# Performance work log

Hardware: AMD Instinct MI355X
Metric: run time of the kernel (lower is better)

## Reference

```python
import math
import jax, jax.numpy as jnp
from jax import lax
import numpy as np

D_MODEL = 1024
BATCH = 8
SEQ = 4096
DEPTH = 2

GRID_W = 64
CTX_LEN = 256
D_FF = 2816
N_MOD = 9
EPS = 1e-6
NEG = -1e30

SSM_WIDTH = 384
SSM_GROUP = 16
SSM_GROUPS = SSM_WIDTH // SSM_GROUP
SSM_STATE = 64
DT_MIN = 1e-3
DT_MAX = 1e-1

HEAD_DIM = 64
GQA_HEADS = 8
GQA_KV_HEADS = 2
GQA_WIDTH = GQA_HEADS * HEAD_DIM
GQA_KV_WIDTH = GQA_KV_HEADS * HEAD_DIM
WINDOW = 128
Q_BLOCK = 128
ROPE_THETA = 10000.0

NA_HEADS = 8
NA_WIDTH = NA_HEADS * HEAD_DIM
NA_ROWS_MAX = 8
NA_COLS = 16

N_BRANCH = 3
IN_SPLITS = (SSM_WIDTH, GQA_WIDTH, GQA_KV_WIDTH, GQA_KV_WIDTH, NA_WIDTH, NA_WIDTH, NA_WIDTH, N_BRANCH * D_MODEL)
N_IN = SSM_WIDTH + GQA_WIDTH + 2 * GQA_KV_WIDTH + 3 * NA_WIDTH + N_BRANCH * D_MODEL


def rmsnorm(x, g):
    xf = x.astype(jnp.float32)
    y = xf * lax.rsqrt(jnp.mean(xf * xf, axis=-1, keepdims=True) + EPS)
    return (y * g.astype(jnp.float32)).astype(x.dtype)


def modulate(h, shift, scale):
    return h * (1.0 + scale) + shift


def swiglu(h, wg, wu, wd):
    return (jax.nn.silu(h @ wg) * (h @ wu)) @ wd


def split_in(z):
    offs = np.cumsum(IN_SPLITS)[:-1]
    return jnp.split(z, [int(o) for o in offs], axis=-1)


def to_heads(t, n):
    return t.reshape(t.shape[:2] + (n, HEAD_DIM))


def joint_softmax(parts, sink=None):
    sizes = [p.shape[-1] for p in parts]
    cols = list(parts)
    if sink is not None:
        cols.append(jnp.broadcast_to(sink, parts[0].shape[:-1] + (1,)))
    probs = jax.nn.softmax(jnp.concatenate(cols, axis=-1), axis=-1)
    offs = np.cumsum(sizes)
    return [probs[..., int(o) - s:int(o)] for o, s in zip(offs, sizes)]


def axial_rope_tables(n_tokens):
    t = jnp.arange(n_tokens)
    pos = jnp.stack([t // GRID_W, t % GRID_W], axis=-1).astype(jnp.float32)
    half = HEAD_DIM // 2
    inv = ROPE_THETA ** (-jnp.arange(0, half, 2, dtype=jnp.float32) / half)
    ang = pos[:, :, None] * inv
    return jnp.cos(ang), jnp.sin(ang)


def apply_axial_rope(x, cos, sin):
    b_, l_, h_, _ = x.shape
    xs = x.reshape(b_, l_, h_, 2, 2, HEAD_DIM // 4)
    x1, x2 = xs[..., 0, :], xs[..., 1, :]
    cs, sn = cos[None, :, None], sin[None, :, None]
    out = jnp.stack([x1 * cs - x2 * sn, x1 * sn + x2 * cs], axis=-2)
    return out.reshape(x.shape).astype(x.dtype)


def s5_discretize(a_re, a_im, log_dt, b_re, b_im):
    f32 = jnp.float32
    lam = lax.complex(a_re.astype(f32), a_im.astype(f32))
    dt = jnp.exp(log_dt.astype(f32))[:, None]
    lam_bar = jnp.exp(lam * dt)
    b = lax.complex(b_re.astype(f32), b_im.astype(f32))
    b_bar = ((lam_bar - 1.0) / lam)[..., None] * b
    return lam_bar, b_bar


def s5_scan(u, lam_bar, b_bar, s0):
    bu = lax.complex(jnp.einsum('blgi,gpi->blgp', u, b_bar.real),
                     jnp.einsum('blgi,gpi->blgp', u, b_bar.imag))
    if s0 is not None:
        bu = bu.at[:, 0].add(lam_bar * s0)
    a = jnp.broadcast_to(lam_bar, (1, u.shape[1]) + lam_bar.shape)

    def combine(left, right):
        a_l, b_l = left
        a_r, b_r = right
        return a_l * a_r, a_r * b_l + b_r

    _, states = lax.associative_scan(combine, (a, bu), axis=1)
    return states


def s5_readout(states, c_re, c_im):
    return (jnp.einsum('blgp,gip->blgi', states.real, c_re)
            - jnp.einsum('blgp,gip->blgi', states.imag, c_im))


def s5_mixer(u, uc, p, ctx_out):
    f32 = jnp.float32
    b_, l_, _ = u.shape
    n_c = uc.shape[1]
    ul = u.astype(f32).reshape(b_, l_, SSM_GROUPS, SSM_GROUP)
    ucg = uc.astype(f32).reshape(b_, n_c, SSM_GROUPS, SSM_GROUP)
    d = p['ssm_d'].astype(f32).reshape(SSM_GROUPS, SSM_GROUP)
    y = d * ul
    yc = d * ucg if ctx_out else None
    for direction in range(2):
        lam_bar, b_bar = s5_discretize(p['ssm_a_re'][direction], p['ssm_a_im'][direction],
                                       p['ssm_log_dt'][direction], p['ssm_b_re'][direction], p['ssm_b_im'][direction])
        c_re = p['ssm_c_re'][direction].astype(f32)
        c_im = p['ssm_c_im'][direction].astype(f32)
        rev = (lambda t: jnp.flip(t, axis=1)) if direction == 1 else (lambda t: t)
        st_c = s5_scan(rev(ucg), lam_bar, b_bar, None)
        st_l = s5_scan(rev(ul), lam_bar, b_bar, st_c[:, -1])
        y = y + rev(s5_readout(st_l, c_re, c_im))
        if ctx_out:
            yc = yc + rev(s5_readout(st_c, c_re, c_im))
    w_glu = p['ssm_w_glu']

    def glu(t):
        t = jax.nn.gelu(t.reshape(t.shape[:2] + (SSM_WIDTH,)))
        return (t * jax.nn.sigmoid(t @ w_glu)).astype(u.dtype)

    return glu(y), (glu(yc) if ctx_out else None)


def window_gqa_latent(q, k, v, kc, vc, sink):
    b_, l_, h_, dh = q.shape
    grp = h_ // GQA_KV_HEADS
    nb = l_ // Q_BLOCK
    span = Q_BLOCK + 2 * WINDOW
    scale = dh ** -0.5
    pad = ((0, 0), (WINDOW, WINDOW), (0, 0), (0, 0))
    kp, vp = jnp.pad(k, pad), jnp.pad(v, pad)
    qb = q.reshape(b_, nb, Q_BLOCK, GQA_KV_HEADS, grp, dh).transpose(1, 0, 2, 3, 4, 5)
    sink_l = sink.astype(jnp.float32).reshape(GQA_KV_HEADS, grp)[None, :, :, None, None]

    def block(args):
        i, qi = args
        start = i * Q_BLOCK
        kb = lax.dynamic_slice_in_dim(kp, start, span, axis=1)
        vb = lax.dynamic_slice_in_dim(vp, start, span, axis=1)
        qpos = start + jnp.arange(Q_BLOCK)
        kpos = start - WINDOW + jnp.arange(span)
        valid = ((jnp.abs(qpos[:, None] - kpos[None, :]) <= WINDOW)
                 & (kpos >= 0)[None, :] & (kpos < l_)[None, :])
        s_loc = jnp.einsum('bqkgd,bskd->bkgqs', qi, kb, preferred_element_type=jnp.float32) * scale
        s_loc = jnp.where(valid, s_loc, NEG)
        s_ctx = jnp.einsum('bqkgd,bckd->bkgqc', qi, kc, preferred_element_type=jnp.float32) * scale
        p_loc, p_ctx = joint_softmax([s_loc, s_ctx], sink_l)
        return (jnp.einsum('bkgqs,bskd->bqkgd', p_loc.astype(v.dtype), vb)
                + jnp.einsum('bkgqc,bckd->bqkgd', p_ctx.astype(v.dtype), vc))

    out = lax.map(block, (jnp.arange(nb), qb))
    return out.transpose(1, 0, 2, 3, 4, 5).reshape(b_, l_, h_ * dh)


def neighborhood_attn_latent(q, k, v, kc, vc, rpb):
    b_, l_, h_, dh = q.shape
    rows = l_ // GRID_W
    kh = min(NA_ROWS_MAX, rows)
    kw = NA_COLS
    scale = dh ** -0.5
    qg = q.reshape(b_, rows, GRID_W, h_, dh).transpose(1, 0, 2, 3, 4)
    kg = k.reshape(b_, rows, GRID_W, h_, dh)
    vg = v.reshape(b_, rows, GRID_W, h_, dh)
    cols = np.arange(GRID_W)
    col_start = np.clip(cols - kw // 2, 0, GRID_W - kw)
    col_idx = col_start[:, None] + np.arange(kw)[None, :]
    col_bias_idx = col_idx - cols[:, None] + (kw - 1)
    rpb_c = rpb.astype(jnp.float32)[:, :, col_bias_idx]

    def row_block(args):
        r, qr = args
        rs = jnp.clip(r - kh // 2, 0, rows - kh)
        kband = lax.dynamic_slice_in_dim(kg, rs, kh, axis=1)
        vband = lax.dynamic_slice_in_dim(vg, rs, kh, axis=1)
        k_nb = kband[:, :, col_idx]
        v_nb = vband[:, :, col_idx]
        row_bias_idx = rs + jnp.arange(kh) - r + (NA_ROWS_MAX - 1)
        bias = rpb_c[:, row_bias_idx].transpose(0, 2, 1, 3)
        s_loc = jnp.einsum('bchd,bicjhd->bhcij', qr, k_nb, preferred_element_type=jnp.float32) * scale + bias[None]
        s_loc = s_loc.reshape(b_, h_, GRID_W, kh * kw)
        s_ctx = jnp.einsum('bchd,bkhd->bhck', qr, kc, preferred_element_type=jnp.float32) * scale
        p_loc, p_ctx = joint_softmax([s_loc, s_ctx])
        p_loc = p_loc.reshape(b_, h_, GRID_W, kh, kw)
        return (jnp.einsum('bhcij,bicjhd->bchd', p_loc.astype(v.dtype), v_nb)
                + jnp.einsum('bhck,bkhd->bchd', p_ctx.astype(v.dtype), vc))

    out = lax.map(row_block, (jnp.arange(rows), qg))
    return out.transpose(1, 0, 2, 3, 4).reshape(b_, l_, h_ * dh)


def context_self_attn(q, k, v, sink):
    b_, n_c, h_, dh = q.shape
    hkv = k.shape[2]
    grp = h_ // hkv
    qg = q.reshape(b_, n_c, hkv, grp, dh)
    s = jnp.einsum('bqkgd,bckd->bkgqc', qg, k, preferred_element_type=jnp.float32) * dh ** -0.5
    sk = None if sink is None else sink.astype(jnp.float32).reshape(hkv, grp)[None, :, :, None, None]
    (pr,) = joint_softmax([s], sk)
    o = jnp.einsum('bkgqc,bckd->bqkgd', pr.astype(v.dtype), v)
    return o.reshape(b_, n_c, h_ * dh)


def merge_branches(y_ssm, y_gqa, y_na, gates, p):
    g_s, g_a, g_n = jnp.split(gates, N_BRANCH, axis=-1)
    m = (jax.nn.sigmoid(g_s) * (y_ssm @ p['w_p_ssm'])
         + jax.nn.sigmoid(g_a) * (y_gqa @ p['w_p_gqa'])
         + jax.nn.sigmoid(g_n) * (y_na @ p['w_p_na']))
    return m @ p['w_out']


def ffn_half(h_stream, m, gain, w):
    h = modulate(rmsnorm(h_stream, gain), m[0], m[1])
    return h_stream + 0.5 * m[2] * swiglu(h, *w)


def trunk_layer(x, xc, p, cos, sin, ctx_out):
    ml = jnp.split(p['mod_lat'], N_MOD, axis=-1)
    mc = jnp.split(p['mod_ctx'], N_MOD, axis=-1)
    g = p['norm_g']
    x = ffn_half(x, ml[0:3], g[0], p['ffn1'])
    xc = ffn_half(xc, mc[0:3], g[0], p['ffn1'])
    h = modulate(rmsnorm(x, g[1]), ml[3], ml[4])
    hc = modulate(rmsnorm(xc, g[1]), mc[3], mc[4])
    u, gq, gk, gv, nq, nk, nv, gates = split_in(h @ p['w_in'])
    uc, gqc, gkc, gvc, nqc, nkc, nvc, gates_c = split_in(hc @ p['w_in'])
    y_ssm, y_ssm_c = s5_mixer(u, uc, p, ctx_out)
    kc_a, vc_a = to_heads(gkc, GQA_KV_HEADS), to_heads(gvc, GQA_KV_HEADS)
    y_gqa = window_gqa_latent(apply_axial_rope(to_heads(gq, GQA_HEADS), cos, sin),
                              apply_axial_rope(to_heads(gk, GQA_KV_HEADS), cos, sin),
                              to_heads(gv, GQA_KV_HEADS), kc_a, vc_a, p['gqa_sink'])
    kc_n, vc_n = to_heads(nkc, NA_HEADS), to_heads(nvc, NA_HEADS)
    y_na = neighborhood_attn_latent(to_heads(nq, NA_HEADS), to_heads(nk, NA_HEADS), to_heads(nv, NA_HEADS),
                                    kc_n, vc_n, p['na_rpb'])
    x = x + ml[5] * merge_branches(y_ssm, y_gqa, y_na, gates, p)
    if ctx_out:
        y_gqa_c = context_self_attn(to_heads(gqc, GQA_HEADS), kc_a, vc_a, p['gqa_sink'])
        y_na_c = context_self_attn(to_heads(nqc, NA_HEADS), kc_n, vc_n, None)
        xc = xc + mc[5] * merge_branches(y_ssm_c, y_gqa_c, y_na_c, gates_c, p)
    x = ffn_half(x, ml[6:9], g[2], p['ffn2'])
# ... rest of the reference not shown
```

## Files before the change

### kernel.hip

```cpp
#include <hip/hip_runtime.h>
#include <hip/hip_cooperative_groups.h>
#include <cstdio>
#include <cstdint>
namespace cg = cooperative_groups;
namespace pg8 {
#define PG8_LAS __attribute__((address_space(3)))
typedef unsigned short bf16_t;
typedef short bf16x8 __attribute__((ext_vector_type(8)));
typedef float f32x4 __attribute__((ext_vector_type(4)));
typedef unsigned u32x4 __attribute__((ext_vector_type(4)));
constexpr int BM = 256, BK = 64, HALF = 128, HTB = HALF * BK * 2  , STAGE_BYTES = 8 * HTB, NXCD = 8, WGM = 4;

__host__ __device__ __forceinline__ int lds_byte(int r, int c) { const int st = (r >> 4) * 2 + (c >> 5), rr = r & 15, cc = c & 31, ob = rr * 64 + cc * 2; return st * 1024 + (ob ^ (((ob >> 9) & 1) << 5)); }
__host__ __device__ __forceinline__ void stage_rc(int b, int& R, int& C) { const int st = b / 1024, sb = b % 1024, swz = sb ^ (((sb >> 9) & 1) << 5); R = (st >> 1) * 16 + swz / 64; C = (st & 1) * 32 + (swz % 64) / 2; }
__host__ __device__ __forceinline__ int perm32(int rho) { const int n = rho >> 4, i = rho & 15; return 8 * (i >> 2) + 4 * n + (i & 3); }

struct Unit { int pm, pn; };
struct Gemm { const bf16_t* A; const bf16_t* Bt; int M, N, K, lda, ldb; };

struct StaticOrder {
    int nM, nN, nwg, G, c;
    __host__ __device__ void init(int M, int N, int G_, int c_) { nM = M / BM; nN = N / BM; nwg = nM * nN; G = G_; c = c_; }
    __host__ __device__ bool next(int i, Unit& u) const {
        const long L = (long)i * G + c; if (L >= nwg) return false;
// ... 311 lines not shown
}
__device__ __forceinline__ void zero_rows(bf16_t* p, size_t n16  , int gtid, int gthreads) {
    for (size_t i = gtid; i < n16; i += gthreads) ((u32x4*)p)[i] = (u32x4){0u, 0u, 0u, 0u};
}
__device__ __forceinline__ void mod_gemv(LAS unsigned char* lds, const float* c, const float* cctx, const float* w_ada, const float* b_ada, float* mod, int G) {
    LAS float* sv = (LAS float*)lds;
    LAS float* part = (LAS float*)(lds + 40960);
    int tid = threadIdx.x; asm volatile("" : "+v"(tid));
    for (int i = tid; i < 9 * 1024; i += 512) { const float v = (i < 8192) ? c[i] : cctx[i - 8192]; sv[i] = v / (1.f + expf(-v)); }
    __syncthreads();
    const int col = tid & 31, kseg = tid >> 5;
    for (int item = blockIdx.x; item < 576; item += G) {
        const int l = item / 288, n0 = (item % 288) * 32;
        const float* w = w_ada + (size_t)l * 1024 * 9216 + n0 + col;
        float acc[9];
#pragma unroll
        for (int j = 0; j < 9; ++j) acc[j] = 0.f;
#pragma unroll 4
        for (int kk = 0; kk < 64; ++kk) { const int k = kseg * 64 + kk; const float wv = w[(size_t)k * 9216];
#pragma unroll
            for (int j = 0; j < 9; ++j) acc[j] += sv[j * 1024 + k] * wv; }
#pragma unroll
        for (int j = 0; j < 9; ++j) part[(kseg * 9 + j) * 32 + col] = acc[j];
        __syncthreads();
        if (tid < 288) { const int j = tid >> 5; float s = 0.f;
#pragma unroll
            for (int ks = 0; ks < 16; ++ks) s += part[(ks * 9 + j) * 32 + col];
            mod[((size_t)l * 9 + j) * 9216 + n0 + col] = s + b_ada[l * 9216 + n0 + col]; }
        __syncthreads();
    }
}
__device__ __forceinline__ void make_tables(const float* a_re, const float* a_im, const float* log_dt, const float* b_re, const float* b_im, const float* c_re, const float* c_im,
                                            float2* rope, float2* LAM, float2* LAMT, float2* BB, bf16_t* CT, int gtid, int gthreads) {
    for (int i = gtid; i < 1024; i += gthreads) { const int pos = i >> 4, j = i & 15; const float inv = powf(10000.f, -(float)j / 16.f); const float ang = (float)pos * inv; rope[i] = make_float2(cosf(ang), sinf(ang)); }
    for (int i = gtid; i < 2 * 2 * NGRP * 64; i += gthreads) {
        const float are = a_re[i], aim = a_im[i], dt = expf(log_dt[i >> 6]);
        const float mg = expf(are * dt), lbr = mg * cosf(aim * dt), lbi = mg * sinf(aim * dt);
        const float d2 = are * are + aim * aim, nr = lbr - 1.f, ni = lbi;
        const float cr = (nr * are + ni * aim) / d2, ci = (ni * are - nr * aim) / d2;
        LAM[i] = make_float2(lbr, lbi);
        float pr = lbr, pi = lbi;
#pragma unroll
        for (int s = 0; s < 6; ++s) { const float t = pr * pr - pi * pi; pi = 2.f * pr * pi; pr = t; }
        LAMT[i] = make_float2(pr, pi);
        for (int k = 0; k < 16; ++k) { const float br = b_re[(size_t)i * 16 + k], bi = b_im[(size_t)i * 16 + k]; BB[(size_t)i * 16 + k] = make_float2(cr * br - ci * bi, cr * bi + ci * br); }
    }
    for (int i = gtid; i < 2 * 2 * NGRP * 4 * 64 * 8; i += gthreads) {
        const int e = i & 7, lane = (i >> 3) & 63, ks = (i >> 9) & 3, rest = i >> 11;
        const int n = lane & 15, g4 = lane >> 4, k = 32 * ks + 8 * g4 + e, p = k >> 1;
        const size_t ci = ((size_t)rest * 16 + n) * 64 + p;
        CT[i] = (bf16_t)f2bf((k & 1) ? -c_im[ci] : c_re[ci]);
    }
}
__device__ __forceinline__ void norm_phase(const float* srcL, const float* srcC, const float* g, const float* mod, int ishift, int iscale, bf16_t* H, int nrows, int gw, int NGW, int lane) {
    for (int r = gw; r < nrows; r += NGW) {
        const float* xr = r < MLAT ? srcL + (size_t)r * DM : srcC + (size_t)(r - MLAT) * DM;
        const int j = r < MLAT ? (r >> 12) : 8;
        const float* sh = mod + (size_t)j * 9216 + ishift * 1024; const float* sc = mod + (size_t)j * 9216 + iscale * 1024;
        f32x4 v[4]; float s = 0.f;
#pragma unroll
        for (int q = 0; q < 4; ++q) { v[q] = ((const f32x4*)xr)[lane + 64 * q]; s += (v[q].x * v[q].x + v[q].y * v[q].y) + (v[q].z * v[q].z + v[q].w * v[q].w); }
        const float rstd = rsqrtf(wave_sum(s) * (1.f / DM) + 1e-6f);
#pragma unroll
        for (int q = 0; q < 4; ++q) {
            const f32x4 gg = ((const f32x4*)g)[lane + 64 * q], s1 = ((const f32x4*)sc)[lane + 64 * q], s0 = ((const f32x4*)sh)[lane + 64 * q];
            const f32x4 o = (v[q] * rstd * gg) * (s1 + 1.f) + s0;
            u32x2 w; w.x = pk2(o.x, o.y); w.y = pk2(o.z, o.w);
            ((u32x2*)(H + (size_t)r * DM))[lane + 64 * q] = w;
        }
    }
}
__device__ __forceinline__ void final_norm(float* out, const float* g, int gw, int NGW, int lane) {
    for (int r = gw; r < MLAT; r += NGW) {
        f32x4* xr = (f32x4*)(out + (size_t)r * DM);
        f32x4 v[4]; float s = 0.f;
#pragma unroll
        for (int q = 0; q < 4; ++q) { v[q] = xr[lane + 64 * q]; s += (v[q].x * v[q].x + v[q].y * v[q].y) + (v[q].z * v[q].z + v[q].w * v[q].w); }
        const float rstd = rsqrtf(wave_sum(s) * (1.f / DM) + 1e-6f);
#pragma unroll
        for (int q = 0; q < 4; ++q) xr[lane + 64 * q] = v[q] * rstd * ((const f32x4*)g)[lane + 64 * q];
    }
}

template <bool FINAL>
__device__ __forceinline__ void ssm_chunks(LAS unsigned char* lds, int l, bf16_t* z, const float2* LAM, const float2* BB, const bf16_t* CT, float2* CB, const float* dvec, int gw, int NGW, int lane, int wave, bool skip_ctx = false) {
    LAS float* U = (LAS float*)(lds + wave * 9216);
    LAS unsigned char* Sb = lds + wave * 9216 + 4096;
    for (int task = gw; task < NBATCH * NGRP * NCH; task += NGW) {
        const int grp = task % NGRP, tc = (task / NGRP) % NCH, b = task / (NCH * NGRP);
        const int row0 = tc < 4 ? MLAT + b * CTXL + tc * 64 : b * SEQ + (tc - 4) * 64;
        if (FINAL && skip_ctx && tc < 4) continue;
        {   const bf16_t* up = z + (size_t)(row0 + lane) * LDZ + ZU + grp * 16;
            const u32x4 r0 = *(const u32x4*)up, r1 = *(const u32x4*)(up + 8);
            LAS f32x4* ud = (LAS f32x4*)(U + lane * 16);
            ud[0] = (f32x4){bflo(r0.x), bfhi(r0.x), bflo(r0.y), bfhi(r0.y)}; ud[1] = (f32x4){bflo(r0.z), bfhi(r0.z), bflo(r0.w), bfhi(r0.w)};
            ud[2] = (f32x4){bflo(r1.x), bfhi(r1.x), bflo(r1.y), bfhi(r1.y)}; ud[3] = (f32x4){bflo(r1.z), bfhi(r1.z), bflo(r1.w), bfhi(r1.w)};
        }
        f32x4 yacc[4];
#pragma unroll
        for (int q = 0; q < 4; ++q) yacc[q] = (f32x4){0.f, 0.f, 0.f, 0.f};
        for (int d = 0; d < 2; ++d) {
            const int sc = d == 0 ? tc : (tc < 4 ? 3 - tc : 71 - tc);
            const int pg = ((l * 2 + d) * NGRP + grp);
            const int pidx = pg * 64 + lane;
            const float2 lam = LAM[pidx];
            f32x4 bbv[8];
#pragma unroll
            for (int q = 0; q < 8; ++q) bbv[q] = ((const f32x4*)(BB + (size_t)pidx * 16))[q];
            bf16x8 cf[4];
            if (FINAL) {
#pragma unroll
                for (int ks = 0; ks < 4; ++ks) cf[ks] = *(const bf16x8*)(CT + ((size_t)(pg * 4 + ks) * 64 + lane) * 8);
            }
            const size_t cbi = ((((size_t)b * 2 + d) * NGRP + grp) * NCH + sc) * 64 + lane;
            float sr = 0.f, si = 0.f;
            if (FINAL) { const float2 c0 = CB[cbi]; sr = c0.x; si = c0.y; }
#pragma unroll
            for (int sub = 0; sub < 4; ++sub) {
                const int sb = d == 0 ? sub : 3 - sub;
#pragma unroll 4
                for (int tt = 0; tt < 16; ++tt) {
                    const int ti = d == 0 ? tt : 15 - tt;
                    const LAS f32x4* ur = (const LAS f32x4*)(U + (sb * 16 + ti) * 16);
                    float br = 0.f, bi = 0.f;
#pragma unroll
                    for (int q = 0; q < 4; ++q) { const f32x4 uu = ur[q];
                        br += bbv[2 * q].x * uu.x; bi += bbv[2 * q].y * uu.x; br += bbv[2 * q].z * uu.y; bi += bbv[2 * q].w * uu.y;
                        br += bbv[2 * q + 1].x * uu.z; bi += bbv[2 * q + 1].y * uu.z; br += bbv[2 * q + 1].z * uu.w; bi += bbv[2 * q + 1].w * uu.w; }
                    const float nr = lam.x * sr - lam.y * si + br, ni = lam.x * si + lam.y * sr + bi;
                    sr = nr; si = ni;
                    if (FINAL) *(LAS unsigned*)(Sb + ti * 272 + lane * 4) = pk2(sr, si);
                }
                if (FINAL) {
#pragma unroll
                    for (int ks = 0; ks < 4; ++ks) {
                        const bf16x8 a = *(const LAS bf16x8*)(Sb + (lane & 15) * 272 + (32 * ks + 8 * (lane >> 4)) * 2);
                        if (sb == 0) yacc[0] = __builtin_amdgcn_mfma_f32_16x16x32_bf16(a, cf[ks], yacc[0], 0, 0, 0);
                        else if (sb == 1) yacc[1] = __builtin_amdgcn_mfma_f32_16x16x32_bf16(a, cf[ks], yacc[1], 0, 0, 0);
                        else if (sb == 2) yacc[2] = __builtin_amdgcn_mfma_f32_16x16x32_bf16(a, cf[ks], yacc[2], 0, 0, 0);
                        else yacc[3] = __builtin_amdgcn_mfma_f32_16x16x32_bf16(a, cf[ks], yacc[3], 0, 0, 0);
                    }
                }
            }
            if (!FINAL) CB[cbi] = make_float2(sr, si);
        }
        if (FINAL) {
            const int n = lane & 15, g4 = lane >> 4; const float dv = dvec[grp * 16 + n];
#pragma unroll
            for (int sb = 0; sb < 4; ++sb)
#pragma unroll
                for (int j = 0; j < 4; ++j) { const int tok = sb * 16 + 4 * g4 + j; const float y = yacc[sb][j] + dv * U[tok * 16 + n];
                    z[(size_t)(row0 + tok) * LDZ + ZU + grp * 16 + n] = (bf16_t)f2bf(gelu_tanh(y)); }
        }
        asm volatile("s_waitcnt lgkmcnt(0)" ::: "memory");
    }
}
__device__ __forceinline__ void ssm_carry(int l, const float2* LAMT, float2* CB, int gtid) {
    if (gtid < NBATCH * 2 * NGRP * 64) {
        const int p = gtid & 63, grp = (gtid >> 6) % NGRP, d = (gtid / (64 * NGRP)) & 1;
        const float2 lt = LAMT[((l * 2 + d) * NGRP + grp) * 64 + p];
        float2* base = CB + (size_t)(gtid >> 6) * NCH * 64 + p;
        float cr = 0.f, ci = 0.f;
#pragma unroll 4
        for (int sc = 0; sc < NCH; ++sc) { const float2 t = base[sc * 64]; base[sc * 64] = make_float2(cr, ci);
            const float nr = lt.x * cr - lt.y * ci + t.x, ni = lt.x * ci + lt.y * cr + t.y; cr = nr; ci = ni; }
    }
}

__device__ __forceinline__ void attn_phase(LAS unsigned char* lds, bool ctx_out, bf16_t* z, const float2* rope, const float* sink, const float* rpb, int G, bf16_t* dummy = nullptr) {
    int tid = threadIdx.x; asm volatile("" : "+v"(tid));
    const int lane = tid & 63, wave = tid >> 6, half = wave >> 2, wq = wave & 3, n = lane & 15, g4 = lane >> 4;
    LAS f32x2* ropeL = (LAS f32x2*)(lds + 73728);
    LAS float* rpbL = (LAS float*)(lds + 81920);
    for (int i = tid; i < 1024; i += 512) { const float2 rv = rope[i]; ropeL[i] = (f32x2){rv.x, rv.y}; }
    __syncthreads();
    const int nNA = 2048, nGQ = 2048, nCX = ctx_out ? 256 : 0, total = nNA + nGQ + nCX;
    const int tt = tid & 255, key = tt >> 2, cp = tt & 3;
    const int vkp = tt & 31, vch = 2 * (tt >> 6) + ((tt >> 5) & 1);
    for (int item = blockIdx.x; item < total; item += G) {
        int type, hi;
        if (item < nNA) { type = 1; hi = item * 2 + half; }
        else if (item < nNA + nGQ) { type = 0; hi = (item - nNA) * 2 + half; }
        else { const int r_ = item - nNA - nGQ; if (r_ < 128) { type = 2; hi = r_ * 2 + half; } else { type = 3; hi = (r_ - 128) * 2 + half; } }
        int b, h, qrow0, qcol, kcol, vcol, ntiles, q0 = 0, t_lo = 0, r = 0, rs = 0;
        float mrun = -1e30f, lsum = 0.f;
        if (type == 0) { const int kvh = hi & 1, qc = (hi >> 1) & 255; b = hi >> 9; h = kvh * 4 + wq; q0 = qc * 16; qrow0 = b * SEQ + q0; qcol = ZGQ + h * 64; kcol = ZGK + kvh * 64; vcol = ZGV + kvh * 64; ntiles = 10; t_lo = (q0 - 128) >> 6; mrun = sink[h] * LOG2E; lsum = g4 == 0 ? 1.f : 0.f; }
        else if (type == 1) { h = hi & 7; r = (hi >> 3) & 63; b = hi >> 9; qrow0 = b * SEQ + r * 64 + wq * 16; qcol = ZNQ + h * 64; kcol = ZNK + h * 64; vcol = ZNV + h * 64; ntiles = 12; rs = min(max(r - 4, 0), 56); }
        else if (type == 2) { const int kvh = hi & 1, qc = (hi >> 1) & 15; b = hi >> 5; h = kvh * 4 + wq; qrow0 = MLAT + b * CTXL + qc * 16; qcol = ZGQ + h * 64; kcol = ZGK + kvh * 64; vcol = ZGV + kvh * 64; ntiles = 4; mrun = sink[h] * LOG2E; lsum = g4 == 0 ? 1.f : 0.f; }
        else { h = hi & 7; const int qc = (hi >> 3) & 3; b = hi >> 5; qrow0 = MLAT + b * CTXL + qc * 64 + wq * 16; qcol = ZNQ + h * 64; kcol = ZNK + h * 64; vcol = ZNV + h * 64; ntiles = 4; }
        if (type == 1) { for (int i = tt; i < 465; i += 256) rpbL[half * 480 + i] = rpb[h * 465 + i] * LOG2E; }
        unsigned vmask = 0u;
        if (type == 1) { const int c_ = 16 * wq + n, cs_ = min(max(c_ - 8, 0), 48);
#pragma unroll
            for (int q_ = 0; q_ < 16; ++q_) { const int kc_ = 16 * (q_ >> 2) + 4 * g4 + (q_ & 3); if (kc_ >= cs_ && kc_ < cs_ + 16) vmask |= 1u << q_; } }
        bf16x8 qf[2];
        {   const bf16_t* qp = z + (size_t)(qrow0 + n) * LDZ + qcol;
#pragma unroll
            for (int ks = 0; ks < 2; ++ks) {
                const u32x4 raw = *(const u32x4*)(qp + 32 * ks + 8 * g4);
                float f[8] = {bflo(raw.x), bfhi(raw.x), bflo(raw.y), bfhi(raw.y), bflo(raw.z), bfhi(raw.z), bflo(raw.w), bfhi(raw.w)};
                if (type == 0) {
                    const u32x4 r2 = *(const u32x4*)(qp + 32 * ks + 8 * (g4 ^ 2));
                    const float f2[8] = {bflo(r2.x), bfhi(r2.x), bflo(r2.y), bfhi(r2.y), bflo(r2.z), bfhi(r2.z), bflo(r2.w), bfhi(r2.w)};
                    const int pos = ks == 0 ? ((q0 + n) >> 6) : ((q0 + n) & 63);
#pragma unroll
                    for (int e = 0; e < 8; ++e) { const f32x2 cs = ropeL[pos * 16 + 8 * (g4 & 1) + e]; f[e] = g4 < 2 ? f[e] * cs.x - f2[e] * cs.y : f2[e] * cs.y + f[e] * cs.x; }
                }
                const float qs = 0.125f * LOG2E;
                u32x4 w; w.x = pk2(f[0] * qs, f[1] * qs); w.y = pk2(f[2] * qs, f[3] * qs); w.z = pk2(f[4] * qs, f[5] * qs); w.w = pk2(f[6] * qs, f[7] * qs);
                qf[ks] = __builtin_bit_cast(bf16x8, w);
            }
        }
        f32x4 oacc[4];
#pragma unroll
        for (int q = 0; q < 4; ++q) oacc[q] = (f32x4){0.f, 0.f, 0.f, 0.f};
        u32x4 kr0, kr1, vr0, vr1, kp0, kp1; int skpos = 0; bool srope = false;
        kp0 = kp1 = (u32x4){0u, 0u, 0u, 0u};
#define ATT_LOAD(t_) do { int krow_; srope = false; skpos = 0; \
            if ((t_) < 4) krow_ = MLAT + b * CTXL + (t_) * 64 + key; \
            else if (type == 0) { skpos = 64 * (t_lo + (t_) - 4) + key; krow_ = b * SEQ + min(max(skpos, 0), SEQ - 1); srope = true; } \
            else krow_ = b * SEQ + (rs + (t_) - 4) * 64 + key; \
            const bf16_t* kp_ = z + (size_t)krow_ * LDZ + kcol + 16 * cp; \
            kr0 = *(const u32x4*)kp_; kr1 = *(const u32x4*)(kp_ + 8); \
            { int va_, vb_; if ((t_) < 4) { va_ = MLAT + b * CTXL + (t_) * 64 + 2 * vkp; vb_ = va_ + 1; } \
              else if (type == 0) { const int p0_ = 64 * (t_lo + (t_) - 4) + 2 * vkp; va_ = b * SEQ + min(max(p0_, 0), SEQ - 1); vb_ = b * SEQ + min(max(p0_ + 1, 0), SEQ - 1); } \
              else { va_ = b * SEQ + (rs + (t_) - 4) * 64 + 2 * vkp; vb_ = va_ + 1; } \
              vr0 = *(const u32x4*)(z + (size_t)va_ * LDZ + vcol + 8 * vch); vr1 = *(const u32x4*)(z + (size_t)vb_ * LDZ + vcol + 8 * vch); } \
            if (srope) { const bf16_t* k2_ = z + (size_t)krow_ * LDZ + kcol + 16 * (cp ^ 1); kp0 = *(const u32x4*)k2_; kp1 = *(const u32x4*)(k2_ + 8); } } while (0)
#define ATT_STORE(buf_) do { LAS unsigned char* Kd_ = lds + ((buf_) * 2 + half) * 18432; LAS unsigned char* Vd_ = Kd_ + 9216; \
            if (srope) { const int kc_ = min(max(skpos, 0), SEQ - 1); const int pos_ = cp < 2 ? (kc_ >> 6) : (kc_ & 63); \
                float a_[16] = {bflo(kr0.x), bfhi(kr0.x), bflo(kr0.y), bfhi(kr0.y), bflo(kr0.z), bfhi(kr0.z), bflo(kr0.w), bfhi(kr0.w), bflo(kr1.x), bfhi(kr1.x), bflo(kr1.y), bfhi(kr1.y), bflo(kr1.z), bfhi(kr1.z), bflo(kr1.w), bfhi(kr1.w)}; \
                const float p_[16] = {bflo(kp0.x), bfhi(kp0.x), bflo(kp0.y), bfhi(kp0.y), bflo(kp0.z), bfhi(kp0.z), bflo(kp0.w), bfhi(kp0.w), bflo(kp1.x), bfhi(kp1.x), bflo(kp1.y), bfhi(kp1.y), bflo(kp1.z), bfhi(kp1.z), bflo(kp1.w), bfhi(kp1.w)}; \
                _Pragma("unroll") for (int e_ = 0; e_ < 16; ++e_) { const f32x2 cs_ = ropeL[pos_ * 16 + e_]; a_[e_] = (cp & 1) == 0 ? a_[e_] * cs_.x - p_[e_] * cs_.y : p_[e_] * cs_.y + a_[e_] * cs_.x; } \
                kr0.x = pk2(a_[0], a_[1]); kr0.y = pk2(a_[2], a_[3]); kr0.z = pk2(a_[4], a_[5]); kr0.w = pk2(a_[6], a_[7]); kr1.x = pk2(a_[8], a_[9]); kr1.y = pk2(a_[10], a_[11]); kr1.z = pk2(a_[12], a_[13]); kr1.w = pk2(a_[14], a_[15]); } \
            *(LAS u32x4*)(Kd_ + key * 144 + cp * 32) = kr0; *(LAS u32x4*)(Kd_ + key * 144 + cp * 32 + 16) = kr1; \
// ... 129 lines not shown
        if (old + 1u == (gen + 1u) * nloc) {
            __builtin_amdgcn_fence(__ATOMIC_RELEASE, "agent");
            asm volatile("s_waitcnt vmcnt(0)" ::: "memory");
            const unsigned og = xb_add(&bar[XB_TOP], 1u);
            const unsigned tg = og / nx;
            if (og + 1u == (tg + 1u) * nx) xb_add(&bar[XB_TOPGEN], 1u);
            else XB_SPIN(xb_ld(&bar[XB_TOPGEN]) == tg, bar);
            __builtin_amdgcn_fence(__ATOMIC_ACQUIRE, "agent");
            xb_add(&bar[XB_XGEN(b.x)], 1u);
            asm volatile("s_waitcnt vmcnt(0)" ::: "memory");
        } else {
            XB_SPIN(xb_ld(&bar[XB_XGEN(b.x)]) == gen, bar);
            __builtin_amdgcn_fence(__ATOMIC_ACQUIRE, "agent");
            asm volatile("s_waitcnt vmcnt(0)" ::: "memory");
        }
    }
    __syncthreads();
}

#if EXP_SYNC
#define GSYNC() do { xcd_barrier(xbar); xcd_barrier(xbar); } while (0)
#else
#define GSYNC() xcd_barrier(xbar)
#endif
constexpr size_t WS_BAR = 768 * 1024;
struct Args { const float* in[30]; float* out; unsigned char* ws; };
__device__ __forceinline__ const float* karg(int i) { unsigned off = 8u * (unsigned)i; asm volatile("" : "+s"(off));
    const __attribute__((address_space(4))) char* p = (const __attribute__((address_space(4))) char*)__builtin_amdgcn_kernarg_segment_ptr();
    return *(const float* const __attribute__((address_space(4)))*)(p + off); }

#ifdef NO_GEMM
#define GEMM_CALL(EPI, Aptr, lda_, Btptr, M_, N_, K_, Eobj) do { (void)(Eobj); } while (0)
#else
#define GEMM_CALL(EPI, Aptr, lda_, Btptr, M_, N_, K_, Eobj) do { pg8::Gemm g_{(const bf16_t*)(Aptr), (const bf16_t*)(Btptr), (M_), (N_), (K_), (lda_), (K_)}; pg8::StaticOrder S_; S_.init((M_), (N_), G, (int)blockIdx.x); \
        pg8::gemm_phase<EPI, pg8::StaticOrder, true, true>(lds, g_, S_, Eobj); } while (0)
#endif

#define CONV(W, K, N, WT, kind) do { FRESH_IDS; conv_job(lds, (W), (K), (N), (WT), (kind), gw, NGW, lane, wave); } while (0)
#define FFN_CONV(l_, f_) do { const float* wg_ = karg(7 + 3 * (f_)) + (size_t)(l_) * DM * DFF; const float* wu_ = karg(8 + 3 * (f_)) + (size_t)(l_) * DM * DFF; const float* wd_ = karg(9 + 3 * (f_)) + (size_t)(l_) * DFF * DM; \
        CONV(wg_, DM, DFF, slA, 1); CONV(wu_, DM, DFF, slA, 2); CONV(wd_, DFF, DM, slB, 0); } while (0)


#define FRESH_IDS int tid_ = threadIdx.x; asm volatile("" : "+v"(tid_)); const int lane = tid_ & 63; const int wave = __builtin_amdgcn_readfirstlane(tid_ >> 6); const int gw = blockIdx.x * 8 + wave; const int gtid = blockIdx.x * 512 + tid_; (void)lane; (void)wave; (void)gw; (void)gtid;
template <int l>
__device__ __forceinline__ void layer_body(const Args& args, LAS unsigned char* lds, const XcdBarrier& xbar, const int G, const int NGW, const int gthreads) {
    unsigned char* ws = (unsigned char*)karg(31);
    float* mod = (float*)(ws + WS_MOD); float2* rope = (float2*)(ws + WS_ROPE); float2* LAM = (float2*)(ws + WS_LAM); float2* LAMT = (float2*)(ws + WS_LAMT);
    float2* BB = (float2*)(ws + WS_BB); bf16_t* CT = (bf16_t*)(ws + WS_CT); float2* CB = (float2*)(ws + WS_CB); float* xc = (float*)(ws + WS_XC);
    bf16_t* slA = (bf16_t*)(ws + WS_SLA); bf16_t* slB = (bf16_t*)(ws + WS_SLB); bf16_t* slC = (bf16_t*)(ws + WS_SLC);
    bf16_t* H = (bf16_t*)(ws + WS_H); bf16_t* Z = (bf16_t*)(ws + WS_Z); bf16_t* HID = Z; bf16_t* YS = H;
    const float* x = karg(0); const float* ctx = karg(2); float* out = (float*)karg(30);
    const float* norm_g = karg(6);
    {
        const bool ctx_out = (l == 0);
        const float* srcL = l == 0 ? x : out; const float* srcC = l == 0 ? ctx : xc;
        const float* modl = mod + (size_t)l * 9 * 9216;
        const float* gl = norm_g + (size_t)l * 3 * DM;
        if (l == 1) { FFN_CONV(1, 0); }
        { FRESH_IDS; norm_phase(srcL, srcC, gl, modl, 0, 1, H, MALL, gw, NGW, lane); }
        GSYNC();
        { EpiSwiglu E{HID, DFF}; GEMM_CALL(EpiSwiglu, H, DM, slA, MALL, 2 * DFF, DM, E); }
#if EXP_G1
        GSYNC();
        { EpiSwiglu E{HID, DFF}; GEMM_CALL(EpiSwiglu, H, DM, slA, MALL, 2 * DFF, DM, E); }
#endif
        GSYNC();
        { EpiResid E{srcL, srcC, out, xc, modl, 2, 0.5f}; GEMM_CALL(EpiResid, HID, DFF, slB, MALL, DM, DFF, E); }
        GSYNC();
        CONV(karg(13) + (size_t)l * DM * NIN, DM, NIN, slA, 0);
        { FRESH_IDS; zero_rows(slA + (size_t)NIN * DM, (size_t)(LDZ - NIN) * DM * 2 / 16, gtid, gthreads); }
        CONV(karg(22) + (size_t)l * 384 * 384, 384, 384, slC + SC_GLU, 0);
        { FRESH_IDS; zero_rows(slC + SC_GLU + 384 * 384, (size_t)128 * 384 * 2 / 16, gtid, gthreads); }
        CONV(karg(25) + (size_t)l * 384 * DM, 384, DM, slC + SC_PSSM, 0);
        CONV(karg(26) + (size_t)l * 512 * DM, 512, DM, slC + SC_PGQA, 0);
        CONV(karg(27) + (size_t)l * 512 * DM, 512, DM, slC + SC_PNA, 0);
        CONV(karg(28) + (size_t)l * DM * DM, DM, DM, slC + SC_OUT, 0);
        { FRESH_IDS; norm_phase(out, xc, gl + DM, modl, 3, 4, H, MALL, gw, NGW, lane); }
        GSYNC();
        if constexpr (l == 1) { EpiStore E{Z, LDZ}; pg8::Gemm g_{(const bf16_t*)H, (const bf16_t*)slA, MALL, LDZ, DM, DM, DM}; pg8::G3L1Order S_; S_.init(MLAT, LDZ, G, (int)blockIdx.x);
            pg8::gemm_phase<EpiStore, pg8::G3L1Order, true, true>(lds, g_, S_, E); }
        else { EpiStore E{Z, LDZ}; GEMM_CALL(EpiStore, H, DM, slA, MALL, LDZ, DM, E); }
        GSYNC();
#ifndef NO_SSM
        { FRESH_IDS; ssm_chunks<false>(lds, l, Z, LAM, BB, CT, CB, karg(21) + l * 384, gw, NGW, lane, wave); }
#if EXP_SSMA
        { FRESH_IDS; ssm_chunks<false>(lds, l, Z, LAM, BB, CT, CB, karg(21) + l * 384, gw, NGW, lane, wave); }
#endif
        GSYNC();
        { FRESH_IDS; ssm_carry(l, LAMT, CB, gtid); }
        GSYNC();
        { FRESH_IDS; ssm_chunks<true>(lds, l, Z, LAM, BB, CT, CB, karg(21) + l * 384, gw, NGW, lane, wave, !ctx_out); }
        __syncthreads();
#endif
#ifndef NO_ATTN
#if EXP_ATTN
        attn_phase(lds, ctx_out, Z, rope, karg(23) + l * 8, karg(24) + (size_t)l * 8 * 465, G, H);
        __syncthreads();
#endif
        attn_phase(lds, ctx_out, Z, rope, karg(23) + l * 8, karg(24) + (size_t)l * 8 * 465, G);
#endif
        GSYNC();
        const int Mm = ctx_out ? MALL : MLAT;
        { EpiGlu E{Z + ZU, YS}; GEMM_CALL(EpiGlu, Z + ZU, LDZ, slC + SC_GLU, Mm, 512, 384, E); }
        GSYNC();
        { EpiMerge E{Z + ZGATE, Z + ZM, 1}; GEMM_CALL(EpiMerge, YS, 512, slC + SC_PSSM, Mm, DM, 384, E); }
        { EpiMerge E{Z + ZGATE + 1024, Z + ZM, 0}; GEMM_CALL(EpiMerge, Z + ZGQ, LDZ, slC + SC_PGQA, Mm, DM, 512, E); }
        { EpiMerge E{Z + ZGATE + 2048, Z + ZM, 0}; GEMM_CALL(EpiMerge, Z + ZNQ, LDZ, slC + SC_PNA, Mm, DM, 512, E); }
        GSYNC();
        { EpiResid E{out, xc, out, xc, modl, 5, 1.0f}; GEMM_CALL(EpiResid, Z + ZM, LDZ, slC + SC_OUT, Mm, DM, DM, E); }
        GSYNC();
        FFN_CONV(l, 1);
        { FRESH_IDS; norm_phase(out, xc, gl + 2 * DM, modl, 6, 7, H, Mm, gw, NGW, lane); }
        GSYNC();
        { EpiSwiglu E{HID, DFF}; GEMM_CALL(EpiSwiglu, H, DM, slA, Mm, 2 * DFF, DM, E); }
        GSYNC();
        { EpiResid E{out, xc, out, xc, modl, 8, 0.5f}; GEMM_CALL(EpiResid, HID, DFF, slB, Mm, DM, DFF, E); }
        GSYNC();
        }
}

__global__ void __launch_bounds__(512, 2) fwd_megakernel(Args args) {
    extern __shared__ __attribute__((aligned(16))) unsigned char lds_raw[];
    LAS unsigned char* lds = (LAS unsigned char*)lds_raw;
    cg::grid_group grid = cg::this_grid();
    if (threadIdx.x < 16) ((LAS unsigned*)(lds + LDS_BYTES - 64))[threadIdx.x] = 0u;
    __syncthreads();
    XcdBarrier xbar = xcd_barrier_post((unsigned*)((unsigned char*)karg(31) + WS_BAR), (volatile LAS unsigned*)(lds + LDS_BYTES - 64));
    const int G = gridDim.x, NGW = G * 8, gthreads = G * 512;
    unsigned char* ws = (unsigned char*)karg(31);
    float* mod = (float*)(ws + WS_MOD); float2* rope = (float2*)(ws + WS_ROPE); float2* LAM = (float2*)(ws + WS_LAM); float2* LAMT = (float2*)(ws + WS_LAMT);
    float2* BB = (float2*)(ws + WS_BB); bf16_t* CT = (bf16_t*)(ws + WS_CT); float2* CB = (float2*)(ws + WS_CB); float* xc = (float*)(ws + WS_XC);
    bf16_t* slA = (bf16_t*)(ws + WS_SLA); bf16_t* slB = (bf16_t*)(ws + WS_SLB); bf16_t* slC = (bf16_t*)(ws + WS_SLC);
    bf16_t* H = (bf16_t*)(ws + WS_H); bf16_t* Z = (bf16_t*)(ws + WS_Z); bf16_t* HID = Z; bf16_t* YS = H;
    const float* x = karg(0); const float* ctx = karg(2); float* out = (float*)karg(30);
    const float* norm_g = karg(6);
    mod_gemv(lds, karg(1), karg(3), karg(4), karg(5), mod, G);
    { FRESH_IDS; make_tables(karg(14), karg(15), karg(16), karg(17), karg(18), karg(19), karg(20), rope, LAM, LAMT, BB, CT, gtid, gthreads); }
    __syncthreads();
    FFN_CONV(0, 0);
    grid.sync();

    layer_body<0>(args, lds, xbar, G, NGW, gthreads);
    layer_body<1>(args, lds, xbar, G, NGW, gthreads);
    { FRESH_IDS; final_norm(out, karg(29), gw, NGW, lane); }
}

extern "C" void kernel_launch(void* const* d_in, const int* in_sizes, int n_in, void* d_out, int out_size, void* d_ws, size_t ws_size, hipStream_t stream) {
    static int grid = 0;
    if (grid == 0) {
        if (n_in != 30 || out_size != MLAT * DM || ws_size < WS_END) { fprintf(stderr, "kernel_launch: unexpected problem (n_in %d, out %d, ws %zu < %zu)\n", n_in, out_size, ws_size, (size_t)WS_END); grid = -1; return; }
        int dev = 0, cus = 0, per_cu = 0;
        hipGetDevice(&dev); hipDeviceGetAttribute(&cus, hipDeviceAttributeMultiprocessorCount, dev);
        hipFuncSetAttribute((const void*)fwd_megakernel, hipFuncAttributeMaxDynamicSharedMemorySize, LDS_BYTES);
        hipOccupancyMaxActiveBlocksPerMultiprocessor(&per_cu, (const void*)fwd_megakernel, 512, LDS_BYTES);
        if (per_cu < 1) { fprintf(stderr, "kernel_launch: occupancy query says %d blocks/CU\n", per_cu); per_cu = 1; }
        grid = cus * per_cu;
        (void)hipGetLastError();
    }
    if (grid < 0) return;
    Args a{};
    for (int i = 0; i < 30; ++i) a.in[i] = (const float*)d_in[i];
    a.out = (float*)d_out; a.ws = (unsigned char*)d_ws;
    if (hipMemsetAsync((unsigned char*)d_ws + WS_BAR, 0, 16384, stream) != hipSuccess) { fprintf(stderr, "kernel_launch: memset failed\n"); return; }
    void* kargs[] = {&a};
    hipError_t e = hipLaunchCooperativeKernel((const void*)fwd_megakernel, dim3(grid), dim3(512), kargs, LDS_BYTES, stream);
    if (e != hipSuccess) fprintf(stderr, "cooperative launch failed: %s (grid %d)\n", hipGetErrorString(e), grid);
}
```

Before: 5.929 ms.

## Split SSM scan into zero-state chunk pass and carry-only correction pass

The first SSM pass now computes the full intra-chunk output from a zero initial state and stores it as float32 into a scratch buffer aliased on H. The second pass replays only the homogeneous recurrence from the carried state, with no input projection, and adds that to the stored output before applying D*u and GELU. This moves the B·u work out of the serial final pass, which matters most when context chunks are skipped, and leaves less work after the carry barrier. In exchange it adds an extra float32 write and read of the full SSM output, and reuses H as scratch, which assumes H is large enough and not live at this point.

Measured after the change: 5.785 ms. 2.4% less time.

```diff
diff --git a/kernel.hip b/kernel.hip
--- a/kernel.hip
+++ b/kernel.hip
@@ -417,15 +417,17 @@
     }
 }
 
-template <bool FINAL>
-__device__ __forceinline__ void ssm_chunks(LAS unsigned char* lds, int l, bf16_t* z, const float2* LAM, const float2* BB, const bf16_t* CT, float2* CB, const float* dvec, int gw, int NGW, int lane, int wave, bool skip_ctx = false) {
+template <int MODE>
+__device__ __forceinline__ void ssm_chunks(LAS unsigned char* lds, int l, bf16_t* z, float* YL, const float2* LAM, const float2* BB, const bf16_t* CT, float2* CB, const float* dvec, int gw, int NGW, int lane, int wave, bool skip_ctx = false) {
     LAS float* U = (LAS float*)(lds + wave * 9216);
     LAS unsigned char* Sb = lds + wave * 9216 + 4096;
+    const int n = lane & 15, g4 = lane >> 4;
     for (int task = gw; task < NBATCH * NGRP * NCH; task += NGW) {
         const int grp = task % NGRP, tc = (task / NGRP) % NCH, b = task / (NCH * NGRP);
         const int row0 = tc < 4 ? MLAT + b * CTXL + tc * 64 : b * SEQ + (tc - 4) * 64;
-        if (FINAL && skip_ctx && tc < 4) continue;
-        {   const bf16_t* up = z + (size_t)(row0 + lane) * LDZ + ZU + grp * 16;
+        if (MODE == 1 && skip_ctx && tc < 4) continue;
+        if (MODE == 0) {
+            const bf16_t* up = z + (size_t)(row0 + lane) * LDZ + ZU + grp * 16;
             const u32x4 r0 = *(const u32x4*)up, r1 = *(const u32x4*)(up + 8);
             LAS f32x4* ud = (LAS f32x4*)(U + lane * 16);
             ud[0] = (f32x4){bflo(r0.x), bfhi(r0.x), bflo(r0.y), bfhi(r0.y)}; ud[1] = (f32x4){bflo(r0.z), bfhi(r0.z), bflo(r0.w), bfhi(r0.w)};
@@ -440,52 +442,59 @@
             const int pidx = pg * 64 + lane;
             const float2 lam = LAM[pidx];
             f32x4 bbv[8];
-#pragma unroll
-            for (int q = 0; q < 8; ++q) bbv[q] = ((const f32x4*)(BB + (size_t)pidx * 16))[q];
+            if (MODE == 0) {
+#pragma unroll
+                for (int q = 0; q < 8; ++q) bbv[q] = ((const f32x4*)(BB + (size_t)pidx * 16))[q];
+            }
             bf16x8 cf[4];
-            if (FINAL) {
-#pragma unroll
-                for (int ks = 0; ks < 4; ++ks) cf[ks] = *(const bf16x8*)(CT + ((size_t)(pg * 4 + ks) * 64 + lane) * 8);
-            }
+#pragma unroll
+            for (int ks = 0; ks < 4; ++ks) cf[ks] = *(const bf16x8*)(CT + ((size_t)(pg * 4 + ks) * 64 + lane) * 8);
             const size_t cbi = ((((size_t)b * 2 + d) * NGRP + grp) * NCH + sc) * 64 + lane;
             float sr = 0.f, si = 0.f;
-            if (FINAL) { const float2 c0 = CB[cbi]; sr = c0.x; si = c0.y; }
+            if (MODE == 1) { const float2 c0 = CB[cbi]; sr = c0.x; si = c0.y; }
 #pragma unroll
             for (int sub = 0; sub < 4; ++sub) {
                 const int sb = d == 0 ? sub : 3 - sub;
 #pragma unroll 4
                 for (int tt = 0; tt < 16; ++tt) {
                     const int ti = d == 0 ? tt : 15 - tt;
-                    const LAS f32x4* ur = (const LAS f32x4*)(U + (sb * 16 + ti) * 16);
                     float br = 0.f, bi = 0.f;
-#pragma unroll
-                    for (int q = 0; q < 4; ++q) { const f32x4 uu = ur[q];
-                        br += bbv[2 * q].x * uu.x; bi += bbv[2 * q].y * uu.x; br += bbv[2 * q].z * uu.y; bi += bbv[2 * q].w * uu.y;
-                        br += bbv[2 * q + 1].x * uu.z; bi += bbv[2 * q + 1].y * uu.z; br += bbv[2 * q + 1].z * uu.w; bi += bbv[2 * q + 1].w * uu.w; }
+                    if (MODE == 0) {
+                        const LAS f32x4* ur = (const LAS f32x4*)(U + (sb * 16 + ti) * 16);
+#pragma unroll
+                        for (int q = 0; q < 4; ++q) { const f32x4 uu = ur[q];
+                            br += bbv[2 * q].x * uu.x; bi += bbv[2 * q].y * uu.x; br += bbv[2 * q].z * uu.y; bi += bbv[2 * q].w * uu.y;
+                            br += bbv[2 * q + 1].x * uu.z; bi += bbv[2 * q + 1].y * uu.z; br += bbv[2 * q + 1].z * uu.w; bi += bbv[2 * q + 1].w * uu.w; }
+                    }
                     const float nr = lam.x * sr - lam.y * si + br, ni = lam.x * si + lam.y * sr + bi;
                     sr = nr; si = ni;
-                    if (FINAL) *(LAS unsigned*)(Sb + ti * 272 + lane * 4) = pk2(sr, si);
+                    *(LAS unsigned*)(Sb + ti * 272 + lane * 4) = pk2(sr, si);
                 }
-                if (FINAL) {
-#pragma unroll
-                    for (int ks = 0; ks < 4; ++ks) {
-                        const bf16x8 a = *(const LAS bf16x8*)(Sb + (lane & 15) * 272 + (32 * ks + 8 * (lane >> 4)) * 2);
-                        if (sb == 0) yacc[0] = __builtin_amdgcn_mfma_f32_16x16x32_bf16(a, cf[ks], yacc[0], 0, 0, 0);
-                        else if (sb == 1) yacc[1] = __builtin_amdgcn_mfma_f32_16x16x32_bf16(a, cf[ks], yacc[1], 0, 0, 0);
-                        else if (sb == 2) yacc[2] = __builtin_amdgcn_mfma_f32_16x16x32_bf16(a, cf[ks], yacc[2], 0, 0, 0);
-                        else yacc[3] = __builtin_amdgcn_mfma_f32_16x16x32_bf16(a, cf[ks], yacc[3], 0, 0, 0);
-                    }
+#pragma unroll
+                for (int ks = 0; ks < 4; ++ks) {
+                    const bf16x8 a = *(const LAS bf16x8*)(Sb + n * 272 + (32 * ks + 8 * g4) * 2);
+                    if (sb == 0) yacc[0] = __builtin_amdgcn_mfma_f32_16x16x32_bf16(a, cf[ks], yacc[0], 0, 0, 0);
+                    else if (sb == 1) yacc[1] = __builtin_amdgcn_mfma_f32_16x16x32_bf16(a, cf[ks], yacc[1], 0, 0, 0);
+                    else if (sb == 2) yacc[2] = __builtin_amdgcn_mfma_f32_16x16x32_bf16(a, cf[ks], yacc[2], 0, 0, 0);
+                    else yacc[3] = __builtin_amdgcn_mfma_f32_16x16x32_bf16(a, cf[ks], yacc[3], 0, 0, 0);
                 }
             }
-            if (!FINAL) CB[cbi] = make_float2(sr, si);
+            if (MODE == 0) CB[cbi] = make_float2(sr, si);
         }
-        if (FINAL) {
-            const int n = lane & 15, g4 = lane >> 4; const float dv = dvec[grp * 16 + n];
+        if (MODE == 0) {
 #pragma unroll
             for (int sb = 0; sb < 4; ++sb)
 #pragma unroll
-                for (int j = 0; j < 4; ++j) { const int tok = sb * 16 + 4 * g4 + j; const float y = yacc[sb][j] + dv * U[tok * 16 + n];
-                    z[(size_t)(row0 + tok) * LDZ + ZU + grp * 16 + n] = (bf16_t)f2bf(gelu_tanh(y)); }
+                for (int j = 0; j < 4; ++j) YL[(size_t)(row0 + sb * 16 + 4 * g4 + j) * 384 + grp * 16 + n] = yacc[sb][j];
+        } else {
+            const float dv = dvec[grp * 16 + n];
+#pragma unroll
+            for (int sb = 0; sb < 4; ++sb)
+#pragma unroll
+                for (int j = 0; j < 4; ++j) { const int tok = sb * 16 + 4 * g4 + j; bf16_t* zp = z + (size_t)(row0 + tok) * LDZ + ZU + grp * 16 + n;
+                    const float uu = __builtin_bit_cast(float, (unsigned)(*zp) << 16);
+                    const float y = yacc[sb][j] + YL[(size_t)(row0 + tok) * 384 + grp * 16 + n] + dv * uu;
+                    *zp = (bf16_t)f2bf(gelu_tanh(y)); }
         }
         asm volatile("s_waitcnt lgkmcnt(0)" ::: "memory");
     }
@@ -781,14 +790,14 @@
         else { EpiStore E{Z, LDZ}; GEMM_CALL(EpiStore, H, DM, slA, MALL, LDZ, DM, E); }
         GSYNC();
 #ifndef NO_SSM
-        { FRESH_IDS; ssm_chunks<false>(lds, l, Z, LAM, BB, CT, CB, karg(21) + l * 384, gw, NGW, lane, wave); }
+        { FRESH_IDS; ssm_chunks<0>(lds, l, Z, (float*)H, LAM, BB, CT, CB, karg(21) + l * 384, gw, NGW, lane, wave); }
 #if EXP_SSMA
-        { FRESH_IDS; ssm_chunks<false>(lds, l, Z, LAM, BB, CT, CB, karg(21) + l * 384, gw, NGW, lane, wave); }
+        { FRESH_IDS; ssm_chunks<0>(lds, l, Z, (float*)H, LAM, BB, CT, CB, karg(21) + l * 384, gw, NGW, lane, wave); }
 #endif
         GSYNC();
         { FRESH_IDS; ssm_carry(l, LAMT, CB, gtid); }
         GSYNC();
-        { FRESH_IDS; ssm_chunks<true>(lds, l, Z, LAM, BB, CT, CB, karg(21) + l * 384, gw, NGW, lane, wave, !ctx_out); }
+        { FRESH_IDS; ssm_chunks<1>(lds, l, Z, (float*)H, LAM, BB, CT, CB, karg(21) + l * 384, gw, NGW, lane, wave, !ctx_out); }
         __syncthreads();
 #endif
 #ifndef NO_ATTN
```
